# Optimization experiments

Hardware: AMD Instinct MI355X
Metric: run time of the kernel (lower is better)

## Reference

```python
import math
import jax, jax.numpy as jnp
from jax import lax

D_MODEL = 1024
BATCH = 2
SEQ = 16384
DEPTH = 2

N_A_LAYERS = DEPTH // 2
N_B_LAYERS = DEPTH - N_A_LAYERS
MEM_TOKENS = 256
D_FF = 2816
HEAD_DIM = 64
MEM_HEADS = 4
MEM_WIDTH = MEM_HEADS * HEAD_DIM
MLSTM_HEADS = 4
MLSTM_HEAD_DIM = 192
MLSTM_WIDTH = MLSTM_HEADS * MLSTM_HEAD_DIM
MLSTM_CHUNK = 128
CONV_WIDTH = 4
DILATED_GROUPS = ((128, 1), (512, 4), (2048, 16))
HEADS_PER_GROUP = 4
N_DIL_HEADS = HEADS_PER_GROUP * len(DILATED_GROUPS)
DIL_WIDTH = N_DIL_HEADS * HEAD_DIM
A_IN_WIDTH = 4 * MLSTM_WIDTH + 2 * MLSTM_HEADS + MEM_WIDTH
B_IN_WIDTH = DIL_WIDTH + MEM_WIDTH
NUM_BUCKETS = 32
MAX_DISTANCE = 2048
RMS_EPS = 1e-6
NEG_INF = -1e30
ATTN_SCALE = HEAD_DIM ** -0.5


def rms_norm(x, gain):
    xf = x.astype(jnp.float32)
    y = xf * lax.rsqrt(jnp.mean(xf * xf, axis=-1, keepdims=True) + RMS_EPS)
    return (y * gain.astype(jnp.float32)).astype(x.dtype)


def swiglu(h, w_gate, w_up, w_down):
    return (jax.nn.silu(h @ w_gate) * (h @ w_up)) @ w_down


def causal_conv(x, w):
    C = x.shape[-1]
    return lax.conv_general_dilated(x, w[:, None, :].astype(x.dtype), window_strides=(1,),
                                    padding=[(w.shape[0] - 1, 0)],
                                    dimension_numbers=('NWC', 'WIO', 'NWC'),
                                    feature_group_count=C)


def t5_causal_bucket(dist):
    max_exact = NUM_BUCKETS // 2
    d_f = jnp.maximum(dist, 1).astype(jnp.float32)
    large = max_exact + (jnp.log(d_f / max_exact) / math.log(MAX_DISTANCE / max_exact)
                         * (NUM_BUCKETS - max_exact)).astype(jnp.int32)
    large = jnp.minimum(large, NUM_BUCKETS - 1)
    return jnp.where(dist < max_exact, dist, large)


def mlstm_chunkwise(q, k, v, i_pre, f_pre):
    B, S, H, DK = q.shape
    DV = v.shape[-1]
    L = MLSTM_CHUNK
    NC = S // L
    f32 = jnp.float32

    def chunks(t):
        t = t.astype(f32).reshape(B, NC, L, H, *t.shape[3:])
        return jnp.moveaxis(t, 3, 2)

    qc = chunks(q)
    kc = chunks(k) * (DK ** -0.5)
    vc = chunks(v)
    ic = chunks(i_pre)
    logf = jax.nn.log_sigmoid(chunks(f_pre))
    b = jnp.cumsum(logf, axis=-1)
    b_last = b[..., -1]
    a = b_last[..., None] - b + ic

    def step(carry, xs):
        C, n, m = carry
        k_j, v_j, a_j, bl_j = xs
        m_new = jnp.maximum(bl_j + m, jnp.max(a_j, axis=-1))
        w = jnp.exp(a_j - m_new[..., None])
        decay = jnp.exp(bl_j + m - m_new)
        C_new = decay[..., None, None] * C + jnp.einsum('bhl,bhlk,bhlv->bhkv', w, k_j, v_j)
        n_new = decay[..., None] * n + jnp.einsum('bhl,bhlk->bhk', w, k_j)
        return (C_new, n_new, m_new), (C, n, m)

    init = (jnp.zeros((B, H, DK, DV), f32), jnp.zeros((B, H, DK), f32), jnp.zeros((B, H), f32))
    xs = (jnp.moveaxis(kc, 1, 0), jnp.moveaxis(vc, 1, 0), jnp.moveaxis(a, 1, 0), jnp.moveaxis(b_last, 1, 0))
    _, (C0, n0, m0) = lax.scan(step, init, xs)
    C0 = jnp.moveaxis(C0, 0, 1)
    n0 = jnp.moveaxis(n0, 0, 1)
    m0 = jnp.moveaxis(m0, 0, 1)

    causal = jnp.tril(jnp.ones((L, L), dtype=bool))
    Dlog = jnp.where(causal, b[..., :, None] - b[..., None, :] + ic[..., None, :], NEG_INF)
    g = b + m0[..., None]
    m_t = jnp.maximum(g, jnp.max(Dlog, axis=-1))
    W = jnp.exp(Dlog - m_t[..., None]) * jnp.einsum('bchtk,bchsk->bchts', qc, kc)
    inter = jnp.exp(g - m_t)
    num = jnp.einsum('bchts,bchsv->bchtv', W, vc) + inter[..., None] * jnp.einsum('bchtk,bchkv->bchtv', qc, C0)
    den = jnp.sum(W, axis=-1) + inter * jnp.einsum('bchtk,bchk->bcht', qc, n0)
    h = num / jnp.maximum(jnp.abs(den), jnp.exp(-m_t))[..., None]
    return jnp.moveaxis(h, 2, 3).reshape(B, S, H, DV)


def dilated_group_attention(q, k, v, bias_table, window, dilation):
    B, S, H, E = q.shape
    blk = window // dilation
    span = window
    Lp = -(-S // span) * span
    nb = Lp // span
    pad = ((0, 0), (0, Lp - S), (0, 0), (0, 0))

    def to_blocks(t):
        t = jnp.pad(t.astype(jnp.float32), pad).reshape(B, Lp // dilation, dilation, H, E)
        return jnp.transpose(t, (0, 2, 1, 3, 4)).reshape(B, dilation, nb, blk, H, E)

    qb = to_blocks(q)
    kb = to_blocks(k)
    vb = to_blocks(v)
    prev = lambda t: jnp.pad(t, ((0, 0), (0, 0), (1, 0), (0, 0), (0, 0), (0, 0)))[:, :, :-1]
    kk = jnp.concatenate([prev(kb), kb], axis=3)
    vv = jnp.concatenate([prev(vb), vb], axis=3)

    qi = jnp.arange(blk)[:, None]
    kj = jnp.arange(2 * blk)[None, :]
    m_off = qi + blk - kj
    band = (m_off >= 0) & (m_off <= blk)
    bucket = t5_causal_bucket(jnp.clip(m_off, 0, blk) * dilation)
    bias = jnp.transpose(bias_table.astype(jnp.float32)[bucket], (2, 0, 1))
    n_idx = jnp.arange(nb)[:, None, None]
    allowed = band[None] & ~((n_idx == 0) & (kj[None] < blk))

    s = jnp.einsum('brnqhe,brnkhe->brnhqk', qb, kk) * ATTN_SCALE + bias
    s = jnp.where(allowed[:, None], s, NEG_INF)
    mx = jnp.max(s, axis=-1, keepdims=True)
    p = jnp.exp(s - mx)
    den = jnp.sum(p, axis=-1)
    out = jnp.einsum('brnhqk,brnkhe->brnqhe', p, vv) / jnp.moveaxis(den, 3, 4)[..., None]
    lse = mx[..., 0] + jnp.log(den)

    out = jnp.transpose(out.reshape(B, dilation, Lp // dilation, H, E), (0, 2, 1, 3, 4)).reshape(B, Lp, H, E)[:, :S]
    lse = jnp.moveaxis(lse, 3, 4).reshape(B, dilation, Lp // dilation, H)
    lse = jnp.transpose(lse, (0, 2, 1, 3)).reshape(B, Lp, H)[:, :S]
    return out, lse


def memory_cross_attention(q_mem, mem_n, w_mem_kv, q_gain, k_gain):
    B, S, _ = q_mem.shape
    M = mem_n.shape[1]
    q = rms_norm(q_mem.reshape(B, S, MEM_HEADS, HEAD_DIM), q_gain)
    kv = mem_n @ w_mem_kv
    k = rms_norm(kv[..., :MEM_WIDTH].reshape(B, M, MEM_HEADS, HEAD_DIM), k_gain)
    v = kv[..., MEM_WIDTH:].reshape(B, M, MEM_HEADS, HEAD_DIM)
    s = jnp.einsum('bshe,bmhe->bhsm', q.astype(jnp.float32), k.astype(jnp.float32)) * ATTN_SCALE
    p = jax.nn.softmax(s, axis=-1)
    out = jnp.einsum('bhsm,bmhe->bshe', p, v.astype(jnp.float32))
    return out.reshape(B, S, MEM_WIDTH).astype(q_mem.dtype)


def mlstm_mixer(h, mem_n, w_in, conv_w, gate_bias, h_gain, w_out, w_mem_kv, mq_gain, mk_gain):
    B, S, _ = h.shape
    W = MLSTM_WIDTH
    p = h @ w_in
    qk = jax.nn.silu(causal_conv(p[..., :2 * W], conv_w))
    v = p[..., 2 * W:3 * W]
    o = p[..., 3 * W:4 * W]
    gates = p[..., 4 * W:4 * W + 2 * MLSTM_HEADS].astype(jnp.float32) + gate_bias.astype(jnp.float32)
    q_mem = p[..., 4 * W + 2 * MLSTM_HEADS:]
    heads = lambda t: t.reshape(B, S, MLSTM_HEADS, MLSTM_HEAD_DIM)
    cell = mlstm_chunkwise(heads(qk[..., :W]), heads(qk[..., W:]), heads(v),
                           gates[..., :MLSTM_HEADS], gates[..., MLSTM_HEADS:])
    cell = rms_norm(cell, h_gain).reshape(B, S, W)
    h_a = (jax.nn.sigmoid(o.astype(jnp.float32)) * cell).astype(h.dtype)
    h_m = memory_cross_attention(q_mem, mem_n, w_mem_kv, mq_gain, mk_gain)
    return jnp.concatenate([h_a, h_m], axis=-1) @ w_out


def dilated_mixer(h, mem_n, k_sh, v_sh, w_q, q_gain, w_out, rel_bias, w_mem_kv, mq_gain, mk_gain):
    B, S, _ = h.shape
    p = h @ w_q
    q_d = rms_norm(p[..., :DIL_WIDTH].reshape(B, S, len(DILATED_GROUPS), HEADS_PER_GROUP, HEAD_DIM), q_gain)
    outs, lses = [], []
    for g, (window, dilation) in enumerate(DILATED_GROUPS):
        table = rel_bias[:, g * HEADS_PER_GROUP:(g + 1) * HEADS_PER_GROUP]
        o_g, l_g = dilated_group_attention(q_d[:, :, g], k_sh[:, :, g], v_sh[:, :, g], table, window, dilation)
        outs.append(o_g)
        lses.append(l_g)
    outs = jnp.stack(outs, axis=2)
    alpha = jax.nn.softmax(jnp.stack(lses, axis=2), axis=2)
    h_d = (outs * alpha[..., None]).reshape(B, S, DIL_WIDTH).astype(h.dtype)
    h_m = memory_cross_attention(p[..., DIL_WIDTH:], mem_n, w_mem_kv, mq_gain, mk_gain)
    return jnp.concatenate([h_d, h_m], axis=-1) @ w_out


def setup_inputs(seed: int = 0) -> dict:
    key = jax.random.key(seed)
    ks = iter(jax.random.split(key, 40))
    nrm = lambda shape, scale: jax.random.normal(next(ks), shape, jnp.float32) * scale
    gain = lambda shape: 1.0 + nrm(shape, 0.02)
    D, F = D_MODEL, D_FF
    return {
        'x': nrm((BATCH, SEQ, D), 1.0),
        'mem': nrm((BATCH, MEM_TOKENS, D), 1.0),
        'ffn1_norm': gain((DEPTH, D)),
        'ffn1_w_gate': nrm((DEPTH, D, F), D ** -0.5),
        'ffn1_w_up': nrm((DEPTH, D, F), D ** -0.5),
        'ffn1_w_down': nrm((DEPTH, F, D), F ** -0.5),
        'ffn2_norm': gain((DEPTH, D)),
        'ffn2_w_gate': nrm((DEPTH, D, F), D ** -0.5),
        'ffn2_w_up': nrm((DEPTH, D, F), D ** -0.5),
        'ffn2_w_down': nrm((DEPTH, F, D), F ** -0.5),
        'mix_norm': gain((DEPTH, D)),
        'mem_norm': gain((DEPTH, D)),
        'w_mem_kv': nrm((DEPTH, D, 2 * MEM_WIDTH), D ** -0.5),
        'mem_q_norm': gain((DEPTH, HEAD_DIM)),
        'mem_k_norm': gain((DEPTH, HEAD_DIM)),
        'a_w_in': nrm((N_A_LAYERS, D, A_IN_WIDTH), D ** -0.5),
        'a_conv': nrm((N_A_LAYERS, CONV_WIDTH, 2 * MLSTM_WIDTH), CONV_WIDTH ** -0.5),
        'a_gate_bias': jnp.concatenate([nrm((N_A_LAYERS, MLSTM_HEADS), 0.1),
                                        3.0 + nrm((N_A_LAYERS, MLSTM_HEADS), 0.5)], axis=-1),
        'a_h_norm': gain((N_A_LAYERS, MLSTM_HEADS, MLSTM_HEAD_DIM)),
        'a_w_out': nrm((N_A_LAYERS, MLSTM_WIDTH + MEM_WIDTH, D), (MLSTM_WIDTH + MEM_WIDTH) ** -0.5),
        'b_w_q': nrm((N_B_LAYERS, D, B_IN_WIDTH), D ** -0.5),
        'b_q_norm': gain((N_B_LAYERS, HEAD_DIM)),
        'b_w_out': nrm((N_B_LAYERS, DIL_WIDTH + MEM_WIDTH, D), (DIL_WIDTH + MEM_WIDTH) ** -0.5),
        'kv_norm': gain((D,)),
        'w_kv': nrm((D, 2 * DIL_WIDTH), D ** -0.5),
        'kv_k_norm': gain((HEAD_DIM,)),
        'rel_bias': nrm((NUM_BUCKETS, N_DIL_HEADS), 0.3),
    }


def reference(x, mem, ffn1_norm, ffn1_w_gate, ffn1_w_up, ffn1_w_down,
              ffn2_norm, ffn2_w_gate, ffn2_w_up, ffn2_w_down,
              mix_norm, mem_norm, w_mem_kv, mem_q_norm, mem_k_norm,
              a_w_in, a_conv, a_gate_bias, a_h_norm, a_w_out,
              b_w_q, b_q_norm, b_w_out, kv_norm, w_kv, kv_k_norm, rel_bias):
    B, S, _ = x.shape
    n_groups = len(DILATED_GROUPS)
    k_sh = None
    v_sh = None
    for layer in range(DEPTH):
        x = x + 0.5 * swiglu(rms_norm(x, ffn1_norm[layer]), ffn1_w_gate[layer], ffn1_w_up[layer], ffn1_w_down[layer])
        h = rms_norm(x, mix_norm[layer])
        mem_n = rms_norm(mem, mem_norm[layer])
# ... rest of the reference not shown
```

## Files before the change

### kernel.hip

```cpp
#include <hip/hip_runtime.h>
#include <hip/hip_cooperative_groups.h>
#include <stdint.h>
#include <stdio.h>
namespace cg = cooperative_groups;

typedef unsigned short bf16_t;
typedef __attribute__((ext_vector_type(8))) short bf16x8;
typedef __attribute__((ext_vector_type(4))) float f32x4;
#define LAS __attribute__((address_space(3)))
#define VMWAIT() asm volatile("s_waitcnt vmcnt(0)" ::: "memory")

constexpr int kT = 32768, kS = 16384;
constexpr int NTHR = 512, NWAVE = 8;
constexpr float EPS = 1e-6f;

constexpr size_t GU_SZ = 5632ull * 1024, DN_SZ = 1024ull * 2816, KV_SZ = 1536ull * 1024, IN_SZ = 3584ull * 1024,
                 SQ_SZ = 1024ull * 1024, MKV_SZ = 512ull * 1024;
constexpr size_t W_GU0 = 0, W_GU1 = GU_SZ, W_GU2 = 2 * GU_SZ, W_KV = 3 * GU_SZ, W_GU3 = W_KV + KV_SZ,
                 W_DN0 = W_GU3 + GU_SZ, W_DN1 = W_DN0 + DN_SZ, W_DN2 = W_DN1 + DN_SZ, W_DN3 = W_DN2 + DN_SZ,
                 W_IN = W_DN3 + DN_SZ, W_AOUT = W_IN + IN_SZ, W_BQ = W_AOUT + SQ_SZ, W_BOUT = W_BQ + SQ_SZ,
                 W_MKV0 = W_BOUT + SQ_SZ, W_MKV1 = W_MKV0 + MKV_SZ, W_END = W_MKV1 + MKV_SZ;
constexpr size_t PSZ = (size_t)kT * 768 * 2;
constexpr size_t OFF_W = 0;
constexpr size_t OFF_XB = (W_END * 2 + 255) / 256 * 256;
// ... 27 lines not shown
__shared__ __attribute__((aligned(16))) char smem[146432];

__device__ __forceinline__ bf16_t f2bf(float f) {
  uint32_t u = __float_as_uint(f);
  u += 0x7fffu + ((u >> 16) & 1u);
  return (bf16_t)(u >> 16);
}
__device__ __forceinline__ float bf2f(bf16_t h) { return __uint_as_float(((uint32_t)h) << 16); }
__device__ __forceinline__ float bflo(uint32_t u) { return __uint_as_float(u << 16); }
__device__ __forceinline__ float bfhi(uint32_t u) { return __uint_as_float(u & 0xffff0000u); }
__device__ __forceinline__ uint32_t pack2(float a, float b) { uint32_t r; asm("v_cvt_pk_bf16_f32 %0, %1, %2" : "=v"(r) : "v"(a), "v"(b)); return r; }
__device__ __forceinline__ float dot8(uint4 a, uint4 b) {
  return bflo(a.x) * bflo(b.x) + bfhi(a.x) * bfhi(b.x) + bflo(a.y) * bflo(b.y) + bfhi(a.y) * bfhi(b.y) +
         bflo(a.z) * bflo(b.z) + bfhi(a.z) * bfhi(b.z) + bflo(a.w) * bflo(b.w) + bfhi(a.w) * bfhi(b.w);
}
__device__ __forceinline__ float wave_sum(float v) {
  for (int o = 32; o > 0; o >>= 1) v += __shfl_xor(v, o);
  return v;
}
__device__ __forceinline__ float wave_max(float v) {
  for (int o = 32; o > 0; o >>= 1) v = fmaxf(v, __shfl_xor(v, o));
  return v;
}
__device__ __forceinline__ float dpp_ror_(float v, int) { return v; }
#define DPP_ROR_ADD(v, ctrl) v += __builtin_bit_cast(float, __builtin_amdgcn_update_dpp(0, __builtin_bit_cast(int, v), ctrl, 0xf, 0xf, false))
__device__ __forceinline__ float sum16(float v) {
  DPP_ROR_ADD(v, 0x128); DPP_ROR_ADD(v, 0x124); DPP_ROR_ADD(v, 0x122); DPP_ROR_ADD(v, 0x121);
  return v;
}
#define DPP_ROR_MAX(v, ctrl) v = fmaxf(v, __builtin_bit_cast(float, __builtin_amdgcn_update_dpp(0, __builtin_bit_cast(int, v), ctrl, 0xf, 0xf, false)))
__device__ __forceinline__ float max16(float v) {
  DPP_ROR_MAX(v, 0x128); DPP_ROR_MAX(v, 0x124); DPP_ROR_MAX(v, 0x122); DPP_ROR_MAX(v, 0x121);
  return v;
}
__device__ __forceinline__ float sigmoidf_(float x) { return __builtin_amdgcn_rcpf(1.f + __expf(-x)); }

struct WJob { size_t dst; int Nd, K; };
__device__ __forceinline__ WJob wjob(int j) {
  switch (j) {
    case 0: return {W_GU0, 5632, 1024};
    case 1: return {W_GU1, 5632, 1024};
    case 2: return {W_GU2, 5632, 1024};
    case 3: return {W_GU3, 5632, 1024};
    case 4: return {W_DN0, 1024, 2816};
    case 5: return {W_DN1, 1024, 2816};
    case 6: return {W_DN2, 1024, 2816};
    case 7: return {W_DN3, 1024, 2816};
    case 8: return {W_IN, 3584, 1024};
    case 9: return {W_AOUT, 1024, 1024};
    case 10: return {W_BQ, 1024, 1024};
    case 11: return {W_BOUT, 1024, 1024};
    case 12: return {W_KV, 1536, 1024};
    case 13: return {W_MKV0, 512, 1024};
    default: return {W_MKV1, 512, 1024};
  }
}
__device__ __forceinline__ int headmap(int r256) { const int bj = r256 >> 7, hh = (r256 & 127) >> 5, i = r256 & 31; return hh * 64 + bj * 32 + i; }
__device__ __forceinline__ void wsrc(const Params& P, int j, int n, const float*& p, int& ld, const float*& gain) {
  p = nullptr; ld = 0; gain = nullptr;
  if (j < 4) {
    int layer = j >> 1, which = j & 1;
    int pn = n >> 8, r = n & 255, bj = r >> 7, col = pn * 128 + (r & 127);
    const float* wg = which ? P.ffn2_wg : P.ffn1_wg;
    const float* wu = which ? P.ffn2_wu : P.ffn1_wu;
    p = (bj ? wu : wg) + (size_t)layer * 1024 * 2816 + col;
    ld = 2816;
    gain = (which ? P.ffn2_norm : P.ffn1_norm) + layer * 1024;
  } else if (j < 8) {
    int i = j - 4, layer = i >> 1, which = i & 1;
    p = (which ? P.ffn2_wd : P.ffn1_wd) + (size_t)layer * 2816 * 1024 + n;
    ld = 1024;
  } else if (j == 8) {
    int col = -1;
    if (n < 3072) col = n; else if (n < 3328) col = 3080 + headmap(n - 3072); else if (n < 3336) col = 3072 + (n - 3328);
    if (col >= 0) { p = P.a_w_in + col; ld = 3336; }
    gain = P.mix_norm;
  } else if (j == 9) { p = P.a_w_out + n; ld = 1024; }
  else if (j == 10) { p = P.b_w_q + (n & ~255) + headmap(n & 255); ld = 1024; gain = P.mix_norm + 1024; }
  else if (j == 11) { p = P.b_w_out + n; ld = 1024; }
  else if (j == 12) { int col = (n < 768) ? ((n & ~255) + headmap(n & 255)) : n; p = P.w_kv + col; ld = 1536; gain = P.kv_norm; }
  else { int l = j - 13; int col = (n < 256) ? headmap(n) : n; p = P.w_mem_kv + (size_t)l * 1024 * 512 + col; ld = 512; gain = P.mem_norm + l * 1024; }
}

__device__ __forceinline__ void convert_tile(const Params& P, int j, int t, int lane) {
  bf16_t* W = (bf16_t*)(P.ws + OFF_W);
  WJob wj = wjob(j);
  const int tk_cnt = wj.K >> 6;
  const int tn = t / tk_cnt, tk = t - tn * tk_cnt, n = (tn << 6) + lane, k0 = tk << 6;
  const float* sp; int ld; const float* gain;
  wsrc(P, j, n, sp, ld, gain);
  float v[64];
#pragma unroll
  for (int k = 0; k < 64; ++k) v[k] = sp ? sp[(size_t)(k0 + k) * ld] : 0.f;
  if (gain) {
#pragma unroll
    for (int k4 = 0; k4 < 16; ++k4) {
      const float4 g4 = *(const float4*)(gain + k0 + k4 * 4);
      v[k4 * 4 + 0] *= g4.x; v[k4 * 4 + 1] *= g4.y; v[k4 * 4 + 2] *= g4.z; v[k4 * 4 + 3] *= g4.w;
    }
  }
  VMWAIT();
  bf16_t* dst = W + wj.dst + (size_t)n * wj.K + k0;
#pragma unroll
  for (int k8 = 0; k8 < 8; ++k8) {
    uint4 o;
    o.x = pack2(v[k8 * 8 + 0], v[k8 * 8 + 1]); o.y = pack2(v[k8 * 8 + 2], v[k8 * 8 + 3]);
    o.z = pack2(v[k8 * 8 + 4], v[k8 * 8 + 5]); o.w = pack2(v[k8 * 8 + 6], v[k8 * 8 + 7]);
    *(uint4*)(dst + k8 * 8) = o;
  }
}
__device__ __forceinline__ void wave_convert(const Params& P, int widx, int nwv, bool early) {
  const int lane = threadIdx.x & 63;
  int base = 0;
  for (int j = 0; j < 15; ++j) {
    const bool is_early = (j == 0 || j == 4 || j == 8 || j >= 13);
    if (is_early != early) continue;
    WJob wj = wjob(j);
    const int ntile = (wj.Nd >> 6) * (wj.K >> 6);
    const int first = (widx + nwv - (base % nwv)) % nwv;
    for (int t = first; t < ntile; t += nwv) convert_tile(P, j, t, lane);
    base += ntile;
  }
}
__device__ __forceinline__ void wave_convert_queue(const Params& P, unsigned* counter) {
  const int lane = threadIdx.x & 63;
  for (;;) {
    unsigned t0 = 0;
    if (lane == 0) t0 = __hip_atomic_fetch_add(counter, 2u, __ATOMIC_RELAXED, __HIP_MEMORY_SCOPE_AGENT);
    t0 = (unsigned)__builtin_amdgcn_readfirstlane((int)t0);
    if (t0 >= 7488u) break;
#pragma unroll 1
    for (int e = 0; e < 2; ++e) {
      int t = (int)t0 + e;
      if (t >= 7488) break;
      int j;
      if (t < 4224) { j = 1 + t / 1408; t -= (j - 1) * 1408; }
      else if (t < 6336) { t -= 4224; j = 5 + t / 704; t -= (j - 5) * 704; }
      else if (t < 7104) { t -= 6336; j = 9 + t / 256; t -= (j - 9) * 256; }
      else { t -= 7104; j = 12; }
      convert_tile(P, j, t, lane);
    }
  }
}

__device__ __forceinline__ void phase_convert(const Params& P) {
  bf16_t* W = (bf16_t*)(P.ws + OFF_W);
  float* sT = (float*)smem;
  const int tid = threadIdx.x;
  wave_convert(P, (int)(blockIdx.x * NWAVE + (threadIdx.x >> 6)), (int)(gridDim.x * NWAVE), true);
  bf16_t* xb = (bf16_t*)(P.ws + OFF_XB);
  float* ssq = (float*)(P.ws + OFF_SSQ);
  bf16_t* memb = (bf16_t*)(P.ws + OFF_MEMB);
  float* ssqm = (float*)(P.ws + OFF_SSQM);
  const int lane = tid & 63, gw = blockIdx.x * NWAVE + (tid >> 6), nw = gridDim.x * NWAVE;
  for (int row = gw; row < kT + 512; row += nw) {
    const float* src = (row < kT) ? (P.x + (size_t)row * 1024) : (P.mem + (size_t)(row - kT) * 1024);
    bf16_t* dst = (row < kT) ? (xb + (size_t)row * 1024) : (memb + (size_t)(row - kT) * 1024);
    float* sq = (row < kT) ? (ssq + (size_t)row * 16) : (ssqm + (size_t)(row - kT) * 16);
    float ss = 0.f;
#pragma unroll
    for (int i = 0; i < 4; ++i) {
      float4 v = ((const float4*)src)[lane + 64 * i];
      ss += v.x * v.x + v.y * v.y + v.z * v.z + v.w * v.w;
      uint2 o; o.x = pack2(v.x, v.y); o.y = pack2(v.z, v.w);
      ((uint2*)dst)[lane + 64 * i] = o;
    }
    ss = wave_sum(ss);
    if (lane < 16) sq[lane] = (lane == 0) ? ss : 0.f;
  }
}

constexpr int G8_BM = 256, G8_BK = 64, G8_HALF = 128, G8_HTB = G8_HALF * G8_BK * 2, G8_NXCD = 8, G8_WGM = 8;
__device__ __forceinline__ int lds_byte(int r, int c) { const int st = (r >> 4) * 2 + (c >> 5), rr = r & 15, cc = c & 31, ob = rr * 64 + cc * 2; return st * 1024 + (ob ^ (((ob >> 9) & 1) << 5)); }
__device__ __forceinline__ void stage_rc(int b, int& R, int& C) { const int st = b / 1024, sb = b % 1024, swz = sb ^ (((sb >> 9) & 1) << 5); R = (st >> 1) * 16 + swz / 64; C = (st & 1) * 32 + (swz % 64) / 2; }
__device__ __forceinline__ int perm32(int rho) { const int n = rho >> 4, i = rho & 15; return 8 * (i >> 2) + 4 * n + (i & 3); }
struct Unit { int pm, pn; };
struct StaticOrder {
  int nM, nN, nwg, G, c;
  __device__ void init(int M, int N, int G_, int c_) { nM = M / G8_BM; nN = N / G8_BM; nwg = nM * nN; G = G_; c = c_; }
  __device__ bool next(int i, Unit& u) const {
    const long L = (long)i * G + c; if (L >= nwg) return false;
    int wgid = (int)L; { const int q = nwg / G8_NXCD, r = nwg % G8_NXCD, xcd = wgid % G8_NXCD, off = wgid / G8_NXCD; wgid = (xcd < r ? xcd * (q + 1) : r * (q + 1) + (xcd - r) * q) + off; }
    const int nig = G8_WGM * nN, gid = wgid / nig, fm = gid * G8_WGM, gsz = (nM - fm) < G8_WGM ? (nM - fm) : G8_WGM;
    u.pm = fm + ((wgid % nig) % gsz); u.pn = (wgid % nig) / gsz; return true;
  }
};

__device__ __forceinline__ float rstd_row(const float* ssq, size_t row) {
  const float4* q = (const float4*)(ssq + row * 16);
  float4 a = q[0], b = q[1], c = q[2], d = q[3];
  float s = ((a.x + a.y) + (a.z + a.w)) + ((b.x + b.y) + (b.z + b.w)) + ((c.x + c.y) + (c.z + c.w)) + ((d.x + d.y) + (d.z + d.w));
  return rsqrtf(s * (1.f / 1024.f) + EPS);
}
template <class Epi>
__device__ __forceinline__ void gemm8(const bf16_t* gA, const bf16_t* gBt, int M, int N, int K, const Epi& E, int coff = 0) {
  LAS unsigned char* lds = (LAS unsigned char*)smem;
  StaticOrder S; S.init(M, N, (int)gridDim.x, (int)((blockIdx.x + coff) % gridDim.x));
  const int tid = threadIdx.x, wid = __builtin_amdgcn_readfirstlane(tid >> 6), lane = tid & 63, wr = wid >> 2, wc = wid & 3, fr = lane & 15, fq = lane >> 4;
  const int nt = K / G8_BK;
  unsigned voffA[2], voffB[2];
#pragma unroll
  for (int i = 0; i < 2; ++i) { int R, C; stage_rc(tid * 16 + i * 8192, R, C); const int Rb = Epi::PERM ? ((R & ~31) + perm32(R & 31)) : R;
    voffA[i] = (unsigned)(R * K + C) * 2u; voffB[i] = (unsigned)(Rb * K + C) * 2u; }
  const size_t kstep = (size_t)(G8_BK * 2);
  const size_t hstep = (size_t)G8_HALF * K * 2;
  const size_t tstep = 2 * hstep;
  const unsigned ldsw = (unsigned)wid * 1024u;
  const int aoff = lds_byte(wr * 64 + fr, fq * 8), boff = lds_byte(wc * 32 + fr, fq * 8);
#define PG8_SA(b, h) (((b) * 2 + (h)) * G8_HTB)
#define PG8_SB(b, h) ((4 + (b) * 2 + (h)) * G8_HTB)
#define PG8_STAGE(bufoff, gbase, voff) do { _Pragma("unroll") for (int _i = 0; _i < 2; ++_i) \
    __builtin_amdgcn_global_load_lds((const unsigned*)((const char*)(gbase) + (voff)[_i]), (LAS unsigned*)(lds + (bufoff) + ldsw + _i * 8192), 16, 0, 0); } while (0)
#define PG8_LDA(dst, b, h) do { _Pragma("unroll") for (int m = 0; m < 4; ++m) _Pragma("unroll") for (int k = 0; k < 2; ++k) dst[m][k] = *(const LAS bf16x8*)(lds + PG8_SA(b, h) + aoff + m * 2048 + k * 1024); } while (0)
#define PG8_LDB(dst, b, h) do { _Pragma("unroll") for (int n = 0; n < 2; ++n) _Pragma("unroll") for (int k = 0; k < 2; ++k) dst[n][k] = *(const LAS bf16x8*)(lds + PG8_SB(b, h) + boff + n * 2048 + k * 1024); } while (0)
#define PG8_MMA(ai, bj, At, Bt) do { __builtin_amdgcn_s_setprio(1); _Pragma("unroll") for (int m = 0; m < 4; ++m) _Pragma("unroll") for (int n = 0; n < 2; ++n) _Pragma("unroll") for (int k = 0; k < 2; ++k) \
    acc[ai][bj][m][n] = __builtin_amdgcn_mfma_f32_16x16x32_bf16(Bt[n][k], At[m][k], acc[ai][bj][m][n], 0, 0, 0); __builtin_amdgcn_s_setprio(0); } while (0)
#define PG8_WAIT_V(n) asm volatile("s_waitcnt vmcnt(" #n ")" ::: "memory")
#define PG8_WAIT_L(n) asm volatile("s_waitcnt lgkmcnt(" #n ")" ::: "memory")
#define PG8_BAR __builtin_amdgcn_s_barrier()
#define PG8_SCHED __builtin_amdgcn_sched_barrier(0)
  Unit cur, nxt; int ui = 0;
  if (E.ssq != nullptr) {
    float* sRs = (float*)(smem + 132096);
    Unit uu;
// ... 21 lines not shown
  for (;;) {
    const bool has_next = S.next(ui + 1, nxt);
    const char* nA = has_next ? (const char*)gA + (size_t)nxt.pm * tstep : cA; const char* nB = has_next ? (const char*)gBt + (size_t)nxt.pn * tstep : cB;
    for (int t = 0; t < nt; t += 2) {
      const bool last = (t == nt - 2);
      const char* a1 = cA + (size_t)(t + 1) * kstep;
      const char* a2 = last ? nA : cA + (size_t)(t + 2) * kstep; const char* b2 = last ? nB : cB + (size_t)(t + 2) * kstep;
      const char* a3 = a2 + kstep; const char* b3 = b2 + kstep;
      PG8_LDB(B0, 0, 0); PG8_SCHED; PG8_LDA(At, 0, 0); PG8_STAGE(PG8_SA(1, 1), a1 + hstep, voffA);
      PG8_WAIT_L(8); PG8_BAR; PG8_WAIT_L(0); PG8_MMA(0, 0, At, B0); PG8_BAR; PG8_SCHED;
      PG8_LDB(B1, 0, 1); PG8_STAGE(PG8_SB(0, 0), b2, voffB);
      PG8_BAR; PG8_WAIT_L(0); PG8_MMA(0, 1, At, B1); PG8_BAR;
      PG8_LDA(At, 0, 1); PG8_STAGE(PG8_SA(0, 0), a2, voffA);
      PG8_BAR; PG8_WAIT_L(0); PG8_MMA(1, 0, At, B0); PG8_BAR; PG8_SCHED;
      PG8_STAGE(PG8_SB(0, 1), b2 + hstep, voffB);
      PG8_WAIT_V(6); PG8_BAR; PG8_MMA(1, 1, At, B1); PG8_BAR;
      PG8_LDB(B0, 1, 0); PG8_SCHED; PG8_LDA(At, 1, 0); PG8_STAGE(PG8_SA(0, 1), a2 + hstep, voffA);
      PG8_WAIT_L(8); PG8_BAR; PG8_WAIT_L(0); PG8_MMA(0, 0, At, B0); PG8_BAR; PG8_SCHED;
      PG8_LDB(B1, 1, 1); PG8_STAGE(PG8_SB(1, 0), b3, voffB);
      PG8_BAR; PG8_WAIT_L(0); PG8_MMA(0, 1, At, B1); PG8_BAR;
      PG8_LDA(At, 1, 1); PG8_STAGE(PG8_SA(1, 0), a3, voffA);
      PG8_BAR; PG8_WAIT_L(0); PG8_MMA(1, 0, At, B0); PG8_BAR; PG8_SCHED;
      PG8_STAGE(PG8_SB(1, 1), b3 + hstep, voffB);
      PG8_WAIT_V(6); PG8_BAR; PG8_MMA(1, 1, At, B1); PG8_BAR;
    }
    E(acc, cur, ui, wr, wc, fr, fq);
    if (!has_next) break;
#pragma unroll
    for (int a = 0; a < 2; ++a)
#pragma unroll
      for (int b = 0; b < 2; ++b)
#pragma unroll
        for (int m = 0; m < 4; ++m)
#pragma unroll
          for (int n = 0; n < 2; ++n) acc[a][b][m][n] = (f32x4){0.f, 0.f, 0.f, 0.f};
    cur = nxt; cA = nA; cB = nB; ++ui;
  }
  PG8_WAIT_V(0);
  if (wr == 0) PG8_BAR;
  PG8_BAR;
#undef PG8_SA
#undef PG8_SB
#undef PG8_STAGE
#undef PG8_LDA
#undef PG8_LDB
#undef PG8_MMA
#undef PG8_WAIT_V
#undef PG8_WAIT_L
#undef PG8_BAR
#undef PG8_SCHED
}

typedef f32x4 Acc8[2][2][4][2];
__device__ __forceinline__ float sumq4(float v) {
  v += __shfl_xor(v, 16); v += __shfl_xor(v, 32);
  return v;
}
__device__ __forceinline__ void rstd8(int ui, int wr, int fr, float (&rs)[2][4]) {
  const float* sRs = (const float*)(smem + 132096) + ui * 256 + wr * 64 + fr;
#pragma unroll
  for (int ai = 0; ai < 2; ++ai)
#pragma unroll
    for (int m = 0; m < 4; ++m) rs[ai][m] = sRs[ai * 128 + m * 16];
}
__device__ __forceinline__ uint4 pack8(f32x4 a, f32x4 b) {
  uint4 o; o.x = pack2(a[0], a[1]); o.y = pack2(a[2], a[3]); o.z = pack2(b[0], b[1]); o.w = pack2(b[2], b[3]); return o;
}
__device__ __forceinline__ void epi8_swiglu(const Acc8& acc, const Unit& u, int ui, int wr, int wc, int fr, int fq, const float* ssq, bf16_t* H) {
  float rs8[2][4];
  rstd8(ui, wr, fr, rs8);
#pragma unroll
  for (int ai = 0; ai < 2; ++ai)
#pragma unroll
    for (int m = 0; m < 4; ++m) {
      const size_t row = (size_t)u.pm * 256 + ai * 128 + wr * 64 + m * 16 + fr;
      const float rs = rs8[ai][m];
      f32x4 h0, h1;
#pragma unroll
      for (int jj = 0; jj < 4; ++jj) {
        float g0 = acc[ai][0][m][0][jj] * rs, u0 = acc[ai][1][m][0][jj] * rs, g1 = acc[ai][0][m][1][jj] * rs, u1 = acc[ai][1][m][1][jj] * rs;
        h0[jj] = g0 * __builtin_amdgcn_rcpf(1.f + __expf(-g0)) * u0;
        h1[jj] = g1 * __builtin_amdgcn_rcpf(1.f + __expf(-g1)) * u1;
      }
      *(uint4*)(H + row * 2816 + u.pn * 128 + wc * 32 + fq * 8) = pack8(h0, h1);
    }
}
__device__ __forceinline__ void epi8_plain(const Acc8& acc, const Unit& u, int ui, int wr, int wc, int fr, int fq, const float* ssq, bf16_t* dst, int ld, int col0) {
  float rs8[2][4];
  rstd8(ui, wr, fr, rs8);
#pragma unroll
  for (int ai = 0; ai < 2; ++ai)
#pragma unroll
    for (int m = 0; m < 4; ++m) {
      const size_t row = (size_t)u.pm * 256 + ai * 128 + wr * 64 + m * 16 + fr;
      const float rs = rs8[ai][m];
#pragma unroll
      for (int bj = 0; bj < 2; ++bj)
        *(uint4*)(dst + row * ld + col0 + bj * 128 + wc * 32 + fq * 8) = pack8(acc[ai][bj][m][0] * rs, acc[ai][bj][m][1] * rs);
    }
}
__device__ __forceinline__ void epi8_headnorm(const Acc8& acc, const Unit& u, int ui, int wr, int wc, int fr, int fq, const float* ssq, const float* gain,
                                              float scale, bf16_t* dst, int ld, int colbase) {
  f32x4 gn[2][2];
#pragma unroll
  for (int bj = 0; bj < 2; ++bj)
#pragma unroll
    for (int n = 0; n < 2; ++n) gn[bj][n] = *(const f32x4*)(gain + bj * 32 + fq * 8 + n * 4) * scale;
  VMWAIT();
  float rs8[2][4];
  rstd8(ui, wr, fr, rs8);
#pragma unroll
  for (int ai = 0; ai < 2; ++ai)
#pragma unroll
    for (int m = 0; m < 4; ++m) {
      const size_t row = (size_t)u.pm * 256 + ai * 128 + wr * 64 + m * 16 + fr;
      const float rs = rs8[ai][m];
      float ss = 0.f;
#pragma unroll
      for (int bj = 0; bj < 2; ++bj)
#pragma unroll
        for (int n = 0; n < 2; ++n) {
          const f32x4 a = acc[ai][bj][m][n];
          ss += a[0] * a[0] + a[1] * a[1] + a[2] * a[2] + a[3] * a[3];
        }
      ss = sumq4(ss) * rs * rs;
      const float r2 = rsqrtf(ss * (1.f / 64.f) + EPS) * rs;
#pragma unroll
      for (int bj = 0; bj < 2; ++bj)
        *(uint4*)(dst + row * ld + colbase + wc * 64 + bj * 32 + fq * 8) = pack8(acc[ai][bj][m][0] * r2 * gn[bj][0], acc[ai][bj][m][1] * r2 * gn[bj][1]);
    }
}

struct Epi8Swiglu {
  static constexpr bool PERM = true;
  const float* ssq; bf16_t* H;
  __device__ __forceinline__ void operator()(const Acc8& acc, const Unit& u, int ui, int wr, int wc, int fr, int fq) const { epi8_swiglu(acc, u, ui, wr, wc, fr, fq, ssq, H); }
};
struct Epi8Resid {
  static constexpr bool PERM = false;
  static constexpr const float* ssq = nullptr;
  const float* xin; float* xout; bf16_t* xb; float* ssqo; float scale;
  __device__ __forceinline__ void operator()(const Acc8& acc, const Unit& u, int ui, int wr, int wc, int fr, int fq) const {
#pragma unroll
    for (int ai = 0; ai < 2; ++ai)
#pragma unroll
      for (int mh = 0; mh < 2; ++mh) {
        f32x4 xv[2][2][2];
#pragma unroll
        for (int m2 = 0; m2 < 2; ++m2)
#pragma unroll
          for (int bj = 0; bj < 2; ++bj)
#pragma unroll
            for (int n = 0; n < 2; ++n)
              xv[m2][bj][n] = *(const f32x4*)(xin + ((size_t)u.pm * 256 + ai * 128 + wr * 64 + (mh * 2 + m2) * 16 + fr) * 1024 + u.pn * 256 + bj * 128 + wc * 32 + n * 16 + fq * 4);
        VMWAIT();
#pragma unroll
        for (int m2 = 0; m2 < 2; ++m2) {
          const int m = mh * 2 + m2;
          const size_t row = (size_t)u.pm * 256 + ai * 128 + wr * 64 + m * 16 + fr;
          float ss = 0.f;
#pragma unroll
          for (int bj = 0; bj < 2; ++bj)
#pragma unroll
            for (int n = 0; n < 2; ++n) {
              const size_t idx = row * 1024 + u.pn * 256 + bj * 128 + wc * 32 + n * 16 + fq * 4;
              f32x4 v = xv[m2][bj][n] + acc[ai][bj][m][n] * scale;
              *(f32x4*)(xout + idx) = v;
              if (xb != nullptr) { uint2 o; o.x = pack2(v[0], v[1]); o.y = pack2(v[2], v[3]); *(uint2*)(xb + idx) = o; }
              ss += v[0] * v[0] + v[1] * v[1] + v[2] * v[2] + v[3] * v[3];
            }
          ss = sumq4(ss);
          if (fq == 0 && xb != nullptr) ssqo[row * 16 + u.pn * 4 + wc] = ss;
        }
      }
  }
};
struct Epi8InProj {
  static constexpr bool PERM = true;
  const float* ssq; bf16_t* Pbase; bf16_t* Cat; float* G; const float* mq_gain; const float* gate_bias;
  __device__ __forceinline__ void operator()(const Acc8& acc, const Unit& u, int ui, int wr, int wc, int fr, int fq) const {
    if (u.pn < 12) {
      const int arr = u.pn / 3, c0 = (u.pn - arr * 3) * 256;
      epi8_plain(acc, u, ui, wr, wc, fr, fq, ssq, Pbase + (size_t)arr * kT * 768, 768, c0);
    } else if (u.pn == 12) {
      epi8_headnorm(acc, u, ui, wr, wc, fr, fq, ssq, mq_gain, 0.125f, Cat, 1024, 768);
    } else if (wc == 0) {
      float rs8[2][4];
      rstd8(ui, wr, fr, rs8);
      if (fq == 0) {
#pragma unroll
        for (int ai = 0; ai < 2; ++ai)
#pragma unroll
          for (int m = 0; m < 4; ++m) {
            const size_t row = (size_t)u.pm * 256 + ai * 128 + wr * 64 + m * 16 + fr;
            *(f32x4*)(G + row * 8) = acc[ai][0][m][0] * rs8[ai][m];
            *(f32x4*)(G + row * 8 + 4) = acc[ai][0][m][1] * rs8[ai][m];
          }
      }
    }
  }
};
struct Epi8KvFfn {
  static constexpr bool PERM = true;
  const float* ssq; bf16_t* H; bf16_t* Ksh; bf16_t* Vtmp; const float* kgain;
  __device__ __forceinline__ void operator()(const Acc8& acc, const Unit& u, int ui, int wr, int wc, int fr, int fq) const {
    if (u.pn < 22) epi8_swiglu(acc, u, ui, wr, wc, fr, fq, ssq, H);
    else if (u.pn < 25) epi8_headnorm(acc, u, ui, wr, wc, fr, fq, ssq, kgain, 1.f, Ksh, 768, (u.pn - 22) * 256);
    else epi8_plain(acc, u, ui, wr, wc, fr, fq, ssq, Vtmp, 768, (u.pn - 25) * 256);
  }
};
struct Epi8QProj {
  static constexpr bool PERM = true;
  const float* ssq; bf16_t* Cat; const float* qgain; const float* mqgain;
  __device__ __forceinline__ void operator()(const Acc8& acc, const Unit& u, int ui, int wr, int wc, int fr, int fq) const {
    epi8_headnorm(acc, u, ui, wr, wc, fr, fq, ssq, (u.pn < 3) ? qgain : mqgain, 0.125f, Cat, 1024, u.pn * 256);
  }
};
struct Epi8MemKv {
  static constexpr bool PERM = true;
  const float* ssq; bf16_t* Kmem; bf16_t* Vtok; const float* kgain;
  __device__ __forceinline__ void operator()(const Acc8& acc, const Unit& u, int ui, int wr, int wc, int fr, int fq) const {
    if (u.pn == 0) epi8_headnorm(acc, u, ui, wr, wc, fr, fq, ssq, kgain, 1.f, Kmem, 256, 0);
    else epi8_plain(acc, u, ui, wr, wc, fr, fq, ssq, Vtok, 256, 0);
  }
};
__device__ __forceinline__ void memv_transpose(const bf16_t* Vtok, bf16_t* VmT) {
  for (int i = blockIdx.x * NTHR + threadIdx.x; i < 2 * 512 * 256; i += gridDim.x * NTHR) {
    const int mm = i & 255, e = (i >> 8) & 255, lb = i >> 16;
    VmT[i] = Vtok[((size_t)lb * 256 + mm) * 256 + e];
  }
}

__device__ __forceinline__ void phase_vtranspose(const bf16_t* Vtmp, bf16_t* VshT) {
  bf16_t* sT = (bf16_t*)smem;
  const int tid = threadIdx.x;
  for (int item = blockIdx.x; item < 256 * 12; item += gridDim.x) {
    const int head = item % 12, tt = item / 12, tokbase = tt * 128, b = tokbase / kS, pos0 = tokbase - b * kS;
    const int g = head >> 2, d = 1 << (2 * g);
    __syncthreads();
    for (int it = tid; it < 128 * 8; it += NTHR) {
      const int t = it >> 3, e8 = (it & 7) * 8;
      uint4 v = *(const uint4*)(Vtmp + (size_t)(tokbase + t) * 768 + head * 64 + e8);
      sT[(e8 + 0) * 136 + t] = (bf16_t)(v.x & 0xffff); sT[(e8 + 1) * 136 + t] = (bf16_t)(v.x >> 16);
      sT[(e8 + 2) * 136 + t] = (bf16_t)(v.y & 0xffff); sT[(e8 + 3) * 136 + t] = (bf16_t)(v.y >> 16);
      sT[(e8 + 4) * 136 + t] = (bf16_t)(v.z & 0xffff); sT[(e8 + 5) * 136 + t] = (bf16_t)(v.z >> 16);
      sT[(e8 + 6) * 136 + t] = (bf16_t)(v.w & 0xffff); sT[(e8 + 7) * 136 + t] = (bf16_t)(v.w >> 16);
    }
    __syncthreads();
    for (int pc = tid; pc < 64 * 16; pc += NTHR) {
      const int e = pc >> 4, piece = pc & 15;
// ... 551 lines not shown
  __syncthreads();
  if (threadIdx.x == 0) {
    unsigned* bar = b.bar;
    __builtin_amdgcn_s_waitcnt(0);
    unsigned nloc = b.st[0], nx = b.st[1];
    if (nloc == 0u) { xcd_barrier_complete(bar, b.x, nloc, nx); b.st[0] = nloc; b.st[1] = nx; }
    const unsigned old = xb_add(&bar[XB_XSUB(b.x)], 1u);
    const unsigned gen = old / nloc;
    if (old + 1u == (gen + 1u) * nloc) {
      __builtin_amdgcn_fence(__ATOMIC_RELEASE, "agent");
      asm volatile("s_waitcnt vmcnt(0)" ::: "memory");
      const unsigned og = xb_add(&bar[XB_TOP], 1u);
      const unsigned tg = og / nx;
      if (og + 1u == (tg + 1u) * nx) xb_add(&bar[XB_TOPGEN], 1u);
      else XB_SPIN(xb_ld(&bar[XB_TOPGEN]) == tg, bar);
      __builtin_amdgcn_fence(__ATOMIC_ACQUIRE, "agent");
      xb_add(&bar[XB_XGEN(b.x)], 1u);
      asm volatile("s_waitcnt vmcnt(0)" ::: "memory");
    } else {
      XB_SPIN(xb_ld(&bar[XB_XGEN(b.x)]) == gen, bar);
      __builtin_amdgcn_fence(__ATOMIC_ACQUIRE, "agent");
      asm volatile("s_waitcnt vmcnt(0)" ::: "memory");
    }
  }
  __syncthreads();
}
#define grid_barrier() xcd_barrier(xbar_)

constexpr int NPHASE = 17;
#ifndef ONLY_PHASE
#define ONLY_PHASE -1
#endif
#ifndef SKIP12
#define SKIP12 0
#endif
#ifndef SKIP14
#define SKIP14 0
#endif
#define PH(n) (ONLY_PHASE < 0 || ONLY_PHASE == (n))

__device__ __forceinline__ char* launder(char* p) { asm volatile("" : "+s"(p)); return p; }
__global__ void __launch_bounds__(512, 2) fwd_megakernel(Params P, int pb, int pe) {
#define W ((bf16_t*)(wsl + OFF_W))
#define xb ((bf16_t*)(wsl + OFF_XB))
#define H ((bf16_t*)(wsl + OFF_R1))
#define Pbase ((bf16_t*)(wsl + OFF_R1))
#define Ksh ((bf16_t*)(wsl + OFF_R2))
#define Vsh (Ksh + (size_t)kT * 768)
#define Cat ((bf16_t*)(wsl + OFF_CAT))
#define ssq ((float*)(wsl + OFF_SSQ))
#define G ((float*)(wsl + OFF_G))
#define memb ((bf16_t*)(wsl + OFF_MEMB))
#define ssqm ((float*)(wsl + OFF_SSQM))
#define Kmem ((bf16_t*)(wsl + OFF_KMEM))
#define Vmem ((bf16_t*)(wsl + OFF_VMEM))
  if (pe < -12345) cg::this_grid().sync();
  volatile LAS unsigned* xst_ = (volatile LAS unsigned*)(smem + 131072);
  if (threadIdx.x == 0) { xst_[0] = 0u; xst_[1] = 0u; }
  __syncthreads();
  XcdBarrier xbar_;
  xbar_.bar = (unsigned*)(P.ws + OFF_BAR); xbar_.x = 0; xbar_.st = xst_;
  if (pe - pb > 1) xbar_ = xcd_barrier_post((unsigned*)(P.ws + OFF_BAR), xst_);
  if (pb == 100) {
    char* wsl = P.ws;
    for (size_t i = (size_t)blockIdx.x * NTHR + threadIdx.x; i < (size_t)kT * 1024; i += (size_t)gridDim.x * NTHR) P.out[i] = bf2f(Cat[i]);
    return;
  }
  {
    if (pb <= 0 && 0 < pe && PH(0)) { char* wsl = launder(P.ws); Params Q = P; Q.ws = wsl; (void)Q; phase_convert(Q); }
    if (pb <= 0 && 0 + 1 < pe) grid_barrier();
    if (pb <= 1 && 1 < pe && PH(1)) { char* wsl = launder(P.ws); Params Q = P; Q.ws = wsl; (void)Q; gemm8(xb, W + W_GU0, kT, 5632, 1024, Epi8Swiglu{ssq, H}); }
    if (pb <= 1 && 1 + 1 < pe) grid_barrier();
    if (pb <= 2 && 2 < pe && PH(2)) { char* wsl = launder(P.ws); Params Q = P; Q.ws = wsl; (void)Q; { gemm8(H, W + W_DN0, kT, 1024, 2816, Epi8Resid{P.x, P.out, xb, ssq, 0.5f});
      gemm8(memb, W + W_MKV0, 512, 512, 1024, Epi8MemKv{ssqm, Kmem, (bf16_t*)(wsl + OFF_VTOK), P.mem_k_norm}, 64);
      gemm8(memb, W + W_MKV1, 512, 512, 1024, Epi8MemKv{ssqm, Kmem + 512 * 256, (bf16_t*)(wsl + OFF_VTOK) + 512 * 256, P.mem_k_norm + 64}, 192);
    } }
    if (pb <= 2 && 2 + 1 < pe) grid_barrier();
    if (pb <= 3 && 3 < pe && PH(3)) { char* wsl = launder(P.ws); Params Q = P; Q.ws = wsl; (void)Q; {
      gemm8(xb, W + W_IN, kT, 3584, 1024, Epi8InProj{ssq, Pbase, Cat, G, P.mem_q_norm, P.a_gate_bias});
    } }
    if (pb <= 3 && 3 + 1 < pe) grid_barrier();
    if (pb <= 4 && 4 < pe && PH(4)) { char* wsl = launder(P.ws); Params Q = P; Q.ws = wsl; (void)Q; { memv_transpose((const bf16_t*)(wsl + OFF_VTOK), Vmem); phase_prep(Q); } }
    if (pb <= 4 && 4 + 1 < pe) grid_barrier();
    if (pb <= 5 && 5 < pe && PH(5)) { char* wsl = launder(P.ws); Params Q = P; Q.ws = wsl; (void)Q; phase_scan(Q); { const int wv = (int)(threadIdx.x >> 6) * (int)gridDim.x + (int)blockIdx.x, tot = (int)gridDim.x * NWAVE; if (tot > 416 + 64) { memattn_mfma(Q, 0, wv - 416, tot - 416); wave_convert_queue(Q, (unsigned*)(wsl + OFF_BAR) + 3584); } else { memattn_mfma(Q, 0, wv, tot); wave_convert(Q, wv, tot, false); } } }
    if (pb <= 5 && 5 + 1 < pe) grid_barrier();
    if (pb <= 6 && 6 < pe && PH(6)) { char* wsl = launder(P.ws); Params Q = P; Q.ws = wsl; (void)Q; phase_chunk(Q); }
    if (pb <= 6 && 6 + 1 < pe) grid_barrier();
    if (pb <= 7 && 7 < pe && PH(7)) { char* wsl = launder(P.ws); Params Q = P; Q.ws = wsl; (void)Q; gemm8(Cat, W + W_AOUT, kT, 1024, 1024, Epi8Resid{P.out, P.out, xb, ssq, 1.f}); }
    if (pb <= 7 && 7 + 1 < pe) grid_barrier();
    if (pb <= 8 && 8 < pe && PH(8)) { char* wsl = launder(P.ws); Params Q = P; Q.ws = wsl; (void)Q; gemm8(xb, W + W_GU1, kT, 5632, 1024, Epi8Swiglu{ssq, H}); }
    if (pb <= 8 && 8 + 1 < pe) grid_barrier();
    if (pb <= 9 && 9 < pe && PH(9)) { char* wsl = launder(P.ws); Params Q = P; Q.ws = wsl; (void)Q; gemm8(H, W + W_DN1, kT, 1024, 2816, Epi8Resid{P.out, P.out, xb, ssq, 0.5f}); }
    if (pb <= 9 && 9 + 1 < pe) grid_barrier();
    if (pb <= 10 && 10 < pe && PH(10)) { char* wsl = launder(P.ws); Params Q = P; Q.ws = wsl; (void)Q; gemm8(xb, W + W_GU2, kT, 7168, 1024, Epi8KvFfn{ssq, H, Ksh, Cat, P.kv_k_norm}); }
    if (pb <= 10 && 10 + 1 < pe) grid_barrier();
    if (pb <= 11 && 11 < pe && PH(11)) { char* wsl = launder(P.ws); Params Q = P; Q.ws = wsl; (void)Q; { gemm8(H, W + W_DN2, kT, 1024, 2816, Epi8Resid{P.out, P.out, xb, ssq, 0.5f}); phase_vtranspose(Cat, Vsh); } }
    if (pb <= 11 && 11 + 1 < pe) grid_barrier();
    if (pb <= 12 && 12 < pe && PH(12) && !SKIP12) { char* wsl = launder(P.ws); Params Q = P; Q.ws = wsl; (void)Q; gemm8(xb, W + W_BQ, kT, 1024, 1024, Epi8QProj{ssq, Cat, P.b_q_norm, P.mem_q_norm + 64}); }
    if (pb <= 12 && 12 + 1 < pe) grid_barrier();
    if (pb <= 13 && 13 < pe && PH(13)) { char* wsl = launder(P.ws); Params Q = P; Q.ws = wsl; (void)Q; { phase_dilated_mfma(Q); memattn_mfma(Q, 1, (int)blockIdx.x * NWAVE + (int)(threadIdx.x >> 6), (int)gridDim.x * NWAVE); } }
    if (pb <= 13 && 13 + 1 < pe) grid_barrier();
    if (pb <= 14 && 14 < pe && PH(14) && !SKIP14) { char* wsl = launder(P.ws); Params Q = P; Q.ws = wsl; (void)Q; gemm8(Cat, W + W_BOUT, kT, 1024, 1024, Epi8Resid{P.out, P.out, xb, ssq, 1.f}); }
    if (pb <= 14 && 14 + 1 < pe) grid_barrier();
    if (pb <= 15 && 15 < pe && PH(15)) { char* wsl = launder(P.ws); Params Q = P; Q.ws = wsl; (void)Q; gemm8(xb, W + W_GU3, kT, 5632, 1024, Epi8Swiglu{ssq, H}); }
    if (pb <= 15 && 15 + 1 < pe) grid_barrier();
    if (pb <= 16 && 16 < pe && PH(16)) { char* wsl = launder(P.ws); Params Q = P; Q.ws = wsl; (void)Q; gemm8(H, W + W_DN3, kT, 1024, 2816, Epi8Resid{P.out, P.out, nullptr, ssq, 0.5f}); }
  }
}
#undef W
#undef xb
#undef H
#undef Pbase
#undef Ksh
#undef Vsh
#undef Cat
#undef ssq
#undef G
#undef memb
#undef ssqm
#undef Kmem
#undef Vmem

extern "C" void kernel_launch(void* const* d_in, const int* in_sizes, int n_in, void* d_out, int out_size, void* d_ws,
                              size_t ws_size, hipStream_t stream) {
  (void)in_sizes; (void)n_in; (void)out_size;
  static int grid_blocks = 0;
  if (!grid_blocks) {
    int dev = 0, cus = 0, per_cu = 0;
    hipGetDevice(&dev);
    hipDeviceGetAttribute(&cus, hipDeviceAttributeMultiprocessorCount, dev);
    hipOccupancyMaxActiveBlocksPerMultiprocessor(&per_cu, fwd_megakernel, NTHR, 0);
    if (per_cu > 1) per_cu = 1;
    grid_blocks = cus * per_cu;
    if (ws_size < OFF_END) fprintf(stderr, "workspace too small: %zu < %zu\n", ws_size, (size_t)OFF_END);
  }
  Params p{};
  const float** pf = (const float**)&p;
  for (int i = 0; i < 27; ++i) pf[i] = (const float*)d_in[i];
  p.out = (float*)d_out;
  p.ws = (char*)d_ws;
#ifndef RUN_PE
#define RUN_PE NPHASE
#endif
#ifdef MULTI_LAUNCH
  hipError_t e = hipSuccess;
  for (int ph = 0; ph < RUN_PE; ++ph) {
    int pb = ph, pe = ph + 1;
    hipLaunchKernelGGL(fwd_megakernel, dim3(grid_blocks), dim3(NTHR), 0, stream, p, pb, pe);
  }
#else
  hipMemsetAsync((char*)d_ws + OFF_BAR, 0, 16384, stream);
  int pb = 0, pe = RUN_PE;
  void* args[] = {&p, &pb, &pe};
  hipError_t e = hipLaunchCooperativeKernel((void*)fwd_megakernel, dim3(grid_blocks), dim3(NTHR), args, 0, stream);
#endif
  if (e != hipSuccess) fprintf(stderr, "cooperative launch failed: %s (grid %d)\n", hipGetErrorString(e), grid_blocks);
}
```

Measured before the change: 3.938 ms.

## Use nontemporal stores in FFN epilogues and static weight-convert scheduling

Replaces the atomic work-queue weight conversion in phase 5 with a static round-robin split over the waves left after the scan, so the scan waves (index below 416) no longer pull convert tiles. It also inlines convert_tile back into wave_convert. The SwiGLU hidden-activation stores and the residual float stores now use nontemporal stores, to reduce cache pollution from large streaming writes. The risk is that static scheduling balances the convert work less well, and that nontemporal stores can slow the following GEMMs that read H or the residual stream.

```diff
diff --git a/kernel.hip b/kernel.hip
--- a/kernel.hip
+++ b/kernel.hip
@@ -133,64 +133,41 @@
   else { int l = j - 13; int col = (n < 256) ? headmap(n) : n; p = P.w_mem_kv + (size_t)l * 1024 * 512 + col; ld = 512; gain = P.mem_norm + l * 1024; }
 }
 
-__device__ __forceinline__ void convert_tile(const Params& P, int j, int t, int lane) {
+__device__ __forceinline__ void wave_convert(const Params& P, int widx, int nwv, bool early) {
   bf16_t* W = (bf16_t*)(P.ws + OFF_W);
-  WJob wj = wjob(j);
-  const int tk_cnt = wj.K >> 6;
-  const int tn = t / tk_cnt, tk = t - tn * tk_cnt, n = (tn << 6) + lane, k0 = tk << 6;
-  const float* sp; int ld; const float* gain;
-  wsrc(P, j, n, sp, ld, gain);
-  float v[64];
-#pragma unroll
-  for (int k = 0; k < 64; ++k) v[k] = sp ? sp[(size_t)(k0 + k) * ld] : 0.f;
-  if (gain) {
-#pragma unroll
-    for (int k4 = 0; k4 < 16; ++k4) {
-      const float4 g4 = *(const float4*)(gain + k0 + k4 * 4);
-      v[k4 * 4 + 0] *= g4.x; v[k4 * 4 + 1] *= g4.y; v[k4 * 4 + 2] *= g4.z; v[k4 * 4 + 3] *= g4.w;
-    }
-  }
-  VMWAIT();
-  bf16_t* dst = W + wj.dst + (size_t)n * wj.K + k0;
-#pragma unroll
-  for (int k8 = 0; k8 < 8; ++k8) {
-    uint4 o;
-    o.x = pack2(v[k8 * 8 + 0], v[k8 * 8 + 1]); o.y = pack2(v[k8 * 8 + 2], v[k8 * 8 + 3]);
-    o.z = pack2(v[k8 * 8 + 4], v[k8 * 8 + 5]); o.w = pack2(v[k8 * 8 + 6], v[k8 * 8 + 7]);
-    *(uint4*)(dst + k8 * 8) = o;
-  }
-}
-__device__ __forceinline__ void wave_convert(const Params& P, int widx, int nwv, bool early) {
   const int lane = threadIdx.x & 63;
   int base = 0;
   for (int j = 0; j < 15; ++j) {
     const bool is_early = (j == 0 || j == 4 || j == 8 || j >= 13);
     if (is_early != early) continue;
     WJob wj = wjob(j);
-    const int ntile = (wj.Nd >> 6) * (wj.K >> 6);
+    const int tk_cnt = wj.K >> 6, ntile = (wj.Nd >> 6) * tk_cnt;
     const int first = (widx + nwv - (base % nwv)) % nwv;
-    for (int t = first; t < ntile; t += nwv) convert_tile(P, j, t, lane);
+    for (int t = first; t < ntile; t += nwv) {
+      const int tn = t / tk_cnt, tk = t - tn * tk_cnt, n = (tn << 6) + lane, k0 = tk << 6;
+      const float* sp; int ld; const float* gain;
+      wsrc(P, j, n, sp, ld, gain);
+      float v[64];
+#pragma unroll
+      for (int k = 0; k < 64; ++k) v[k] = sp ? sp[(size_t)(k0 + k) * ld] : 0.f;
+      if (gain) {
+#pragma unroll
+        for (int k4 = 0; k4 < 16; ++k4) {
+          const float4 g4 = *(const float4*)(gain + k0 + k4 * 4);
+          v[k4 * 4 + 0] *= g4.x; v[k4 * 4 + 1] *= g4.y; v[k4 * 4 + 2] *= g4.z; v[k4 * 4 + 3] *= g4.w;
+        }
+      }
+      VMWAIT();
+      bf16_t* dst = W + wj.dst + (size_t)n * wj.K + k0;
+#pragma unroll
+      for (int k8 = 0; k8 < 8; ++k8) {
+        uint4 o;
+        o.x = pack2(v[k8 * 8 + 0], v[k8 * 8 + 1]); o.y = pack2(v[k8 * 8 + 2], v[k8 * 8 + 3]);
+        o.z = pack2(v[k8 * 8 + 4], v[k8 * 8 + 5]); o.w = pack2(v[k8 * 8 + 6], v[k8 * 8 + 7]);
+        *(uint4*)(dst + k8 * 8) = o;
+      }
+    }
     base += ntile;
-  }
-}
-__device__ __forceinline__ void wave_convert_queue(const Params& P, unsigned* counter) {
-  const int lane = threadIdx.x & 63;
-  for (;;) {
-    unsigned t0 = 0;
-    if (lane == 0) t0 = __hip_atomic_fetch_add(counter, 2u, __ATOMIC_RELAXED, __HIP_MEMORY_SCOPE_AGENT);
-    t0 = (unsigned)__builtin_amdgcn_readfirstlane((int)t0);
-    if (t0 >= 7488u) break;
-#pragma unroll 1
-    for (int e = 0; e < 2; ++e) {
-      int t = (int)t0 + e;
-      if (t >= 7488) break;
-      int j;
-      if (t < 4224) { j = 1 + t / 1408; t -= (j - 1) * 1408; }
-      else if (t < 6336) { t -= 4224; j = 5 + t / 704; t -= (j - 5) * 704; }
-      else if (t < 7104) { t -= 6336; j = 9 + t / 256; t -= (j - 9) * 256; }
-      else { t -= 7104; j = 12; }
-      convert_tile(P, j, t, lane);
-    }
   }
 }
 
@@ -378,7 +355,8 @@
         h0[jj] = g0 * __builtin_amdgcn_rcpf(1.f + __expf(-g0)) * u0;
         h1[jj] = g1 * __builtin_amdgcn_rcpf(1.f + __expf(-g1)) * u1;
       }
-      *(uint4*)(H + row * 2816 + u.pn * 128 + wc * 32 + fq * 8) = pack8(h0, h1);
+      { typedef unsigned u32x4_t __attribute__((ext_vector_type(4))); const uint4 hv = pack8(h0, h1); u32x4_t hv4 = {hv.x, hv.y, hv.z, hv.w};
+        __builtin_nontemporal_store(hv4, (u32x4_t*)(H + row * 2816 + u.pn * 128 + wc * 32 + fq * 8)); }
     }
 }
 __device__ __forceinline__ void epi8_plain(const Acc8& acc, const Unit& u, int ui, int wr, int wc, int fr, int fq, const float* ssq, bf16_t* dst, int ld, int col0) {
@@ -461,7 +439,7 @@
             for (int n = 0; n < 2; ++n) {
               const size_t idx = row * 1024 + u.pn * 256 + bj * 128 + wc * 32 + n * 16 + fq * 4;
               f32x4 v = xv[m2][bj][n] + acc[ai][bj][m][n] * scale;
-              *(f32x4*)(xout + idx) = v;
+              __builtin_nontemporal_store(v, (f32x4*)(xout + idx));
               if (xb != nullptr) { uint2 o; o.x = pack2(v[0], v[1]); o.y = pack2(v[2], v[3]); *(uint2*)(xb + idx) = o; }
               ss += v[0] * v[0] + v[1] * v[1] + v[2] * v[2] + v[3] * v[3];
             }
@@ -1179,7 +1157,7 @@
     if (pb <= 3 && 3 + 1 < pe) grid_barrier();
     if (pb <= 4 && 4 < pe && PH(4)) { char* wsl = launder(P.ws); Params Q = P; Q.ws = wsl; (void)Q; { memv_transpose((const bf16_t*)(wsl + OFF_VTOK), Vmem); phase_prep(Q); } }
     if (pb <= 4 && 4 + 1 < pe) grid_barrier();
-    if (pb <= 5 && 5 < pe && PH(5)) { char* wsl = launder(P.ws); Params Q = P; Q.ws = wsl; (void)Q; phase_scan(Q); { const int wv = (int)(threadIdx.x >> 6) * (int)gridDim.x + (int)blockIdx.x, tot = (int)gridDim.x * NWAVE; if (tot > 416 + 64) { memattn_mfma(Q, 0, wv - 416, tot - 416); wave_convert_queue(Q, (unsigned*)(wsl + OFF_BAR) + 3584); } else { memattn_mfma(Q, 0, wv, tot); wave_convert(Q, wv, tot, false); } } }
+    if (pb <= 5 && 5 < pe && PH(5)) { char* wsl = launder(P.ws); Params Q = P; Q.ws = wsl; (void)Q; phase_scan(Q); { const int wv = (int)(threadIdx.x >> 6) * (int)gridDim.x + (int)blockIdx.x, tot = (int)gridDim.x * NWAVE; if (tot > 416 + 64) { memattn_mfma(Q, 0, wv - 416, tot - 416); if (wv >= 416) wave_convert(Q, wv - 416, tot - 416, false); } else { memattn_mfma(Q, 0, wv, tot); wave_convert(Q, wv, tot, false); } } }
     if (pb <= 5 && 5 + 1 < pe) grid_barrier();
     if (pb <= 6 && 6 < pe && PH(6)) { char* wsl = launder(P.ws); Params Q = P; Q.ws = wsl; (void)Q; phase_chunk(Q); }
     if (pb <= 6 && 6 + 1 < pe) grid_barrier();
```

New measurement: 3.929 ms. About the same (-0.2%).
